# Kernel tuning notes

Hardware: AMD Instinct MI355X
Metric: run time of the kernel (lower is better)

The kernel has to match this reference:

```python
"""Hybrid bidirectional diffusion / flow-matching backbone over latent tokens with a context prefix.

Inputs:
  x      (BATCH, SEQ, D_MODEL)      noisy latent tokens, flattened grid, row = t // GRID_W, col = t % GRID_W
  c      (BATCH, D_MODEL)           per-sample conditioning (timestep + pooled condition)
  ctx    (BATCH, CTX_LEN, D_MODEL)  context tokens (un-noised prefix, no positions)
  c_ctx  (D_MODEL,)                 learned modulation vector for context tokens
  plus per-layer parameters (stacked per mixer type).
Layer i uses mixer (i mod 3): 0 = Fourier token mixing, 1 = bidirectional mLSTM, 2 = grouped-query
attention with 2-D axial rotary positions. Each layer: RMSNorm -> adaLN shift/scale -> mixer branch
(gated by SiLU path) -> out projection -> adaLN-gated residual add. Output: final RMSNorm of the
latent stream, shape (BATCH, SEQ, D_MODEL).
"""
import functools
import jax, jax.numpy as jnp
from jax import lax

D_MODEL = 2048
BATCH = 16
SEQ = 2048
DEPTH = 4

GRID_W = 64
CTX_LEN = 256
N_MIXERS = 3
EPS = 1e-6

F_GROUPS = 4
M_HEADS = 8
M_DQK = D_MODEL // (2 * M_HEADS)
M_DV = D_MODEL // M_HEADS
M_QK = M_HEADS * M_DQK
M_V = M_HEADS * M_DV
M_CHUNK = 64
M_IN = 2 * M_QK + 3 * M_V + 4 * M_HEADS
A_HEADS = 16
A_KV = 4
A_HD = 128
A_GROUP = A_HEADS // A_KV
A_Q = A_HEADS * A_HD
A_KVW = A_KV * A_HD
A_IN = 2 * A_Q + 2 * A_KVW
A_BLOCK = 128
A_ROT_AXIS = A_HD // 2
ROPE_THETA = 10000.0

N_FNET = (DEPTH + 2) // 3
N_MLSTM = (DEPTH + 1) // 3
N_ATTN = DEPTH // 3


def _rmsnorm(x, g):
    x32 = x.astype(jnp.float32)
    y = x32 * lax.rsqrt(jnp.mean(x32 * x32, axis=-1, keepdims=True) + EPS)
    return (y * g.astype(jnp.float32)).astype(x.dtype)


def _fourier_mix(h):
    B, T, D = h.shape
    hg = h.astype(jnp.float32).reshape(B, T, F_GROUPS, D // F_GROUPS)
    y = jnp.fft.fft2(hg, axes=(1, 3), norm='ortho').real
    return y.reshape(B, T, D).astype(h.dtype)


def _fnet_branch(h, w_gate, w_out):
    return (_fourier_mix(h) * jax.nn.silu(h @ w_gate)) @ w_out


def _mlstm_chunk(carry, xs, emit):
    C, n, m = carry
    q, k, v, ig, lf = xs
    L = lf.shape[-1]
    b = jnp.cumsum(lf, axis=-1)
    b_end = b[..., -1]
    g = b_end[..., None] - b + ig
    m_new = jnp.maximum(b_end + m, jnp.max(g, axis=-1))
    w = jnp.exp(g - m_new[..., None])
    decay = jnp.exp(b_end + m - m_new)
    C_new = decay[..., None, None] * C + jnp.einsum('bhsd,bhse->bhde', k * w[..., None], v)
    n_new = decay[..., None] * n + jnp.einsum('bhs,bhsd->bhd', w, k)
    if not emit:
        return (C_new, n_new, m_new), None
    order = jnp.tril(jnp.ones((L, L), dtype=bool))
    dmat = jnp.where(order, b[..., :, None] - b[..., None, :] + ig[..., None, :], -jnp.inf)
    inter = b + m[..., None]
    m_t = jnp.maximum(inter, jnp.max(dmat, axis=-1))
    s = jnp.einsum('bhtd,bhsd->bhts', q, k) * jnp.exp(dmat - m_t[..., None])
    a = jnp.exp(inter - m_t)
    num = a[..., None] * jnp.einsum('bhtd,bhde->bhte', q, C) + jnp.einsum('bhts,bhse->bhte', s, v)
    den = a * jnp.einsum('bhtd,bhd->bht', q, n) + jnp.sum(s, axis=-1)
    h = num / jnp.maximum(jnp.abs(den), jnp.exp(-m_t))[..., None]
    return (C_new, n_new, m_new), h


def _mlstm_scan(q, k, v, ig, lf, state, emit):
    B, NH, T, _ = q.shape
    nc = T // M_CHUNK

    def to_chunks(a):
        a = a.reshape(a.shape[:2] + (nc, M_CHUNK) + a.shape[3:])
        return jnp.moveaxis(a, 2, 0)

    xs = (to_chunks(q), to_chunks(k), to_chunks(v), to_chunks(ig), to_chunks(lf))
    state, h = lax.scan(functools.partial(_mlstm_chunk, emit=emit), state, xs)
    if emit:
        h = jnp.moveaxis(h, 0, 2).reshape(B, NH, T, M_DV)
    return state, h


def _mlstm_bidir(q, k, v, ig_f, lf_f, ig_b, lf_b, st_f, st_b, emit):
    st_f, h_f = _mlstm_scan(q, k, v, ig_f, lf_f, st_f, emit)
    flip = lambda a: jnp.flip(a, axis=2)
    st_b, h_b = _mlstm_scan(flip(q), flip(k), flip(v), flip(ig_b), flip(lf_b), st_b, emit)
    h = (h_f + flip(h_b)) if emit else None
    return st_f, st_b, h


def _mlstm_branch(h_lat, h_ctx, w_in, b_gate, hn, w_out, ctx_out):
    f32 = jnp.float32
    idx = [M_QK, 2 * M_QK, 2 * M_QK + M_V, 2 * M_QK + 2 * M_V, 2 * M_QK + 2 * M_V + 4 * M_HEADS]

    def project(h):
        B, T, _ = h.shape
        q, k, v, o, g, z = jnp.split(h @ w_in, idx, axis=-1)
        heads = lambda a, d: a.reshape(B, T, M_HEADS, d).transpose(0, 2, 1, 3).astype(f32)
        q = heads(q, M_DQK) * (M_DQK ** -0.5)
        k = heads(k, M_DQK)
        v = heads(v, M_DV)
        g = (g.astype(f32) + b_gate.astype(f32)).reshape(B, T, 4, M_HEADS).transpose(2, 0, 3, 1)
        ig_f, fg_f, ig_b, fg_b = g[0], g[1], g[2], g[3]
        scan_in = (q, k, v, ig_f, jax.nn.log_sigmoid(fg_f), ig_b, jax.nn.log_sigmoid(fg_b))
        return scan_in, o, z

    def finish(h, o, z):
        B, _, T, _ = h.shape
        h = h.transpose(0, 2, 1, 3)
        y = jax.nn.sigmoid(o.astype(f32)).reshape(B, T, M_HEADS, M_DV) * h
        y = _rmsnorm(y, hn.reshape(M_HEADS, M_DV)).reshape(B, T, M_V).astype(z.dtype)
        return (y * jax.nn.silu(z)) @ w_out

    B = h_ctx.shape[0]
    zero = (jnp.zeros((B, M_HEADS, M_DQK, M_DV), f32), jnp.zeros((B, M_HEADS, M_DQK), f32),
            jnp.zeros((B, M_HEADS), f32))
    ctx_in, o_c, z_c = project(h_ctx)
    st_f, st_b, h_c = _mlstm_bidir(*ctx_in, zero, zero, emit=ctx_out)
    lat_in, o_x, z_x = project(h_lat)
    _, _, h_x = _mlstm_bidir(*lat_in, st_f, st_b, emit=True)
    y_lat = finish(h_x, o_x, z_x)
    y_ctx = finish(h_c, o_c, z_c) if ctx_out else None
    return y_lat, y_ctx


def _rope_tables(T):
    rows = T // GRID_W
    r = jnp.repeat(jnp.arange(rows), GRID_W).astype(jnp.float32)
    col = jnp.tile(jnp.arange(GRID_W), rows).astype(jnp.float32)
    freqs = ROPE_THETA ** (-jnp.arange(0, A_ROT_AXIS, 2, dtype=jnp.float32) / A_ROT_AXIS)
    ang = jnp.concatenate([r[:, None] * freqs, col[:, None] * freqs], axis=-1)
    return jnp.cos(ang), jnp.sin(ang)


def _rope(x, cos, sin):
    x32 = x.astype(jnp.float32).reshape(x.shape[:-1] + (A_HD // 2, 2))
    x0, x1 = x32[..., 0], x32[..., 1]
    c = cos[None, :, None, :]
    s = sin[None, :, None, :]
    out = jnp.stack([x0 * c - x1 * s, x0 * s + x1 * c], axis=-1).reshape(x.shape)
    return out.astype(x.dtype)


def _attend(q, k, v):
    B, Tq = q.shape[:2]
    nb = Tq // A_BLOCK
    qb = jnp.moveaxis(q.reshape((B, nb, A_BLOCK) + q.shape[2:]), 1, 0)

    def one(qblk):
        s = jnp.einsum('bqkgd,bskd->bkgqs', qblk, k).astype(jnp.float32) * (A_HD ** -0.5)
        p = jax.nn.softmax(s, axis=-1).astype(v.dtype)
        return jnp.einsum('bkgqs,bskd->bqkgd', p, v)

    o = lax.map(one, qb)
    return jnp.moveaxis(o, 0, 1).reshape(B, Tq, A_Q)


def _attn_branch(h_lat, h_ctx, w_in, qn, kn, w_out, ctx_out):
    def project(h):
        B, T, _ = h.shape
        q, k, v, z = jnp.split(h @ w_in, [A_Q, A_Q + A_KVW, A_Q + 2 * A_KVW], axis=-1)
        q = _rmsnorm(q.reshape(B, T, A_HEADS, A_HD), qn)
        k = _rmsnorm(k.reshape(B, T, A_KV, A_HD), kn)
        v = v.reshape(B, T, A_KV, A_HD)
        return q, k, v, z

    group = lambda q: q.reshape(q.shape[:2] + (A_KV, A_GROUP, A_HD))
    qc, kc, vc, zc = project(h_ctx)
    qx, kx, vx, zx = project(h_lat)
    cos, sin = _rope_tables(h_lat.shape[1])
    qx = _rope(qx, cos, sin)
    kx = _rope(kx, cos, sin)
    k_all = jnp.concatenate([kx, kc], axis=1)
    v_all = jnp.concatenate([vx, vc], axis=1)
    y_lat = (_attend(group(qx), k_all, v_all) * jax.nn.silu(zx)) @ w_out
    y_ctx = ((_attend(group(qc), kc, vc) * jax.nn.silu(zc)) @ w_out) if ctx_out else None
    return y_lat, y_ctx


def setup_inputs(seed: int = 0) -> dict:
    key = jax.random.key(seed)
    ks = jax.random.split(key, 20)
    D = D_MODEL
    nrm = lambda k, shape, s: jax.random.normal(k, shape, jnp.float32) * s
    f_bias = jnp.linspace(3.0, 6.0, M_HEADS, dtype=jnp.float32)
    base = jnp.stack([jnp.zeros_like(f_bias), f_bias, jnp.zeros_like(f_bias), f_bias])
    b_gate = (base[None] + nrm(ks[11], (N_MLSTM, 4, M_HEADS), 0.1)).reshape(N_MLSTM, 4 * M_HEADS)
    return {
        'x': nrm(ks[0], (BATCH, SEQ, D), 1.0),
        'c': nrm(ks[1], (BATCH, D), 1.0),
        'ctx': nrm(ks[2], (BATCH, CTX_LEN, D), 1.0),
        'c_ctx': nrm(ks[3], (D,), 1.0),
        'ada_w': nrm(ks[4], (DEPTH, D, 3 * D), 0.5 * D ** -0.5),
        'ada_b': nrm(ks[5], (DEPTH, 3 * D), 0.01),
        'norm_g': 1.0 + nrm(ks[6], (DEPTH, D), 0.02),
        'fnet_w_gate': nrm(ks[7], (N_FNET, D, D), D ** -0.5),
        'fnet_w_out': nrm(ks[8], (N_FNET, D, D), D ** -0.5),
        'mlstm_w_in': nrm(ks[9], (N_MLSTM, D, M_IN), D ** -0.5),
        'mlstm_b_gate': b_gate,
        'mlstm_hn': 1.0 + nrm(ks[12], (N_MLSTM, M_V), 0.02),
        'mlstm_w_out': nrm(ks[13], (N_MLSTM, M_V, D), M_V ** -0.5),
        'attn_w_in': nrm(ks[14], (N_ATTN, D, A_IN), D ** -0.5),
        'attn_qn': 1.0 + nrm(ks[15], (N_ATTN, A_HD), 0.02),
        'attn_kn': 1.0 + nrm(ks[16], (N_ATTN, A_HD), 0.02),
        'attn_w_out': nrm(ks[17], (N_ATTN, A_Q, D), A_Q ** -0.5),
        'final_g': 1.0 + nrm(ks[18], (D,), 0.02),
    }


def reference(x, c, ctx, c_ctx, ada_w, ada_b, norm_g, fnet_w_gate, fnet_w_out, mlstm_w_in,
              mlstm_b_gate, mlstm_hn, mlstm_w_out, attn_w_in, attn_qn, attn_kn, attn_w_out, final_g):
    sc = jax.nn.silu(c)
    sc_ctx = jax.nn.silu(c_ctx)
    for i in range(DEPTH):
        kind = i % N_MIXERS
        j = i // N_MIXERS
        ctx_out = i != DEPTH - 1
        shift, scale, gate = jnp.split(sc @ ada_w[i] + ada_b[i], 3, axis=-1)
        hx = _rmsnorm(x, norm_g[i]) * (1.0 + scale[:, None]) + shift[:, None]
        hc = None
        if ctx_out or kind != 0:
            shift_c, scale_c, gate_c = jnp.split(sc_ctx @ ada_w[i] + ada_b[i], 3, axis=-1)
            hc = _rmsnorm(ctx, norm_g[i]) * (1.0 + scale_c) + shift_c
        if kind == 0:
            y_x = _fnet_branch(hx, fnet_w_gate[j], fnet_w_out[j])
            y_c = _fnet_branch(hc, fnet_w_gate[j], fnet_w_out[j]) if ctx_out else None
        elif kind == 1:
            y_x, y_c = _mlstm_branch(hx, hc, mlstm_w_in[j], mlstm_b_gate[j], mlstm_hn[j],
                                     mlstm_w_out[j], ctx_out)
        else:
            y_x, y_c = _attn_branch(hx, hc, attn_w_in[j], attn_qn[j], attn_kn[j],
                                    attn_w_out[j], ctx_out)
        x = x + gate[:, None] * y_x
        if ctx_out:
            ctx = ctx + gate_c * y_c
    return _rmsnorm(x, final_g)
```

## Files before the change

kernel.hip:

```cpp
#include <hip/hip_runtime.h>
#include <hip/hip_cooperative_groups.h>
#include <cstdio>
#include <cstdint>
namespace cg = cooperative_groups;

#define LAS __attribute__((address_space(3)))
#define DI __device__ __forceinline__
typedef unsigned short bf16_t;
typedef short bf16x8 __attribute__((ext_vector_type(8)));
typedef short s16x4 __attribute__((ext_vector_type(4)));
typedef float f32x2 __attribute__((ext_vector_type(2)));
typedef float f32x4 __attribute__((ext_vector_type(4)));
typedef float f32x16 __attribute__((ext_vector_type(16)));
typedef unsigned u32x2 __attribute__((ext_vector_type(2)));
typedef unsigned u32x4 __attribute__((ext_vector_type(4)));
typedef __bf16 bf16v2 __attribute__((ext_vector_type(2)));

constexpr int DM = 2048, NB = 16, TL = 2048, TC = 256, TB = TL + TC, NTOK = NB * TB;
constexpr int NWAVES = 8, NTHREADS = 512;
constexpr float EPS = 1e-6f;
constexpr int MOD_LD = 3 * DM;
constexpr int M_WA_ROWS = 6400, M_WB_ROWS = 3072;
constexpr size_t MiB = 1u << 20;
constexpr size_t WS_SCR_ = 301 * MiB;
constexpr size_t WS_MOD = 0;
constexpr size_t MOD_BYTES = (size_t)4 * 17 * MOD_LD * 4;
constexpr size_t WS_BAR = 1792 * 1024, ZERO_BYTES = 2 * MiB;
constexpr size_t WS_MODI = WS_SCR_ + 700 * MiB, MODI_BYTES = (size_t)4 * 17 * MOD_LD * 8;
constexpr float MODI_SCALE = 1073741824.f, MODI_INV = 9.313225746154785e-10f;
constexpr size_t WS_WFG = 2 * MiB, WS_WFO = 18 * MiB, WS_WMA = 34 * MiB, WS_WMB = 59 * MiB, WS_WMO = 71 * MiB, WS_WAI = 79 * MiB, WS_WAO = 99 * MiB;
constexpr size_t WS_DC = 107 * MiB, WS_DT = 108 * MiB, WS_DT2 = 124 * MiB, WS_CTXS = 125 * MiB, WS_H = 157 * MiB, WS_SCR = 301 * MiB;
constexpr size_t WS_END = 1024 * MiB;
constexpr size_t F_G = 0, F_PQX = 144 * MiB, F_PQC = 400 * MiB, F_A1 = 432 * MiB, F_NYQ = 496 * MiB;
constexpr size_t M_Q = 0, M_K = 72 * MiB, M_KVT = 144 * MiB, M_G32 = 360 * MiB, M_HF = 365 * MiB, M_HB = 509 * MiB, M_SO = 0, M_SZ = 144 * MiB;
constexpr size_t A_Q = 0, A_K = 144 * MiB, A_V = 180 * MiB, A_SZ = 216 * MiB;
static_assert(WS_SCR + M_HB + 144 * MiB <= WS_END, "ws map");
constexpr int LDS_BYTES = 152576 + 1024;

DI unsigned pk2(float a, float b) { f32x2 v = {a, b}; return __builtin_bit_cast(unsigned, __builtin_convertvector(v, bf16v2)); }
DI float bf_lo(unsigned w) { return __uint_as_float(w << 16); }
DI float bf_hi(unsigned w) { return __uint_as_float(w & 0xffff0000u); }
DI float wave_sum(float v) {
#pragma unroll
    for (int o = 1; o < 64; o <<= 1) v += __shfl_xor(v, o);
    return v;
}
DI int otid(int wv) { int t; asm volatile("v_mbcnt_lo_u32_b32 %0, -1, 0\n\tv_mbcnt_hi_u32_b32 %0, -1, %0" : "=v"(t)); return wv * 64 + t; }
DI float siluf(float x) { return x / (1.f + __expf(-x)); }
DI float sigmf(float x) { return 1.f / (1.f + __expf(-x)); }
DI void st_bf16x8(bf16_t* p, f32x4 a, f32x4 b) { u32x4 w = {pk2(a[0], a[1]), pk2(a[2], a[3]), pk2(b[0], b[1]), pk2(b[2], b[3])}; *(u32x4*)p = w; }
DI void ld_bf16x8(const bf16_t* p, f32x4& a, f32x4& b) { const u32x4 w = *(const u32x4*)p; a = (f32x4){bf_lo(w.x), bf_hi(w.x), bf_lo(w.y), bf_hi(w.y)}; b = (f32x4){bf_lo(w.z), bf_hi(w.z), bf_lo(w.w), bf_hi(w.w)}; }

DI f32x4 ldmod4(const long long* p) { return (f32x4){(float)p[0] * MODI_INV, (float)p[1] * MODI_INV, (float)p[2] * MODI_INV, (float)p[3] * MODI_INV}; }

struct Args { const float* in[18]; float* out; unsigned char* ws; int ph_lo, ph_hi; };

#define XB_TMO      128
#define XB_XCNT(j)  (256  + 64 * (j))
#define XB_XSUB(j)  (1280 + 64 * (j))
#define XB_XGEN(j)  (2304 + 64 * (j))
#define XB_TOP      3328
#define XB_TOPGEN   3392
#define XCD_BAR_WORDS 3456
#define XB_SPIN_CAP (1u << 18)

__device__ __forceinline__ unsigned xb_ld(unsigned* p)              { return __hip_atomic_load(p, __ATOMIC_RELAXED, __HIP_MEMORY_SCOPE_AGENT); }
// ... 59 lines not shown
namespace pg8 {
constexpr int BM = 256, BK = 64, HALF = 128, HTB = HALF * BK * 2, NXCD = 8;
DI int lds_byte(int r, int c) { const int st = (r >> 4) * 2 + (c >> 5), rr = r & 15, cc = c & 31, ob = rr * 64 + cc * 2; return st * 1024 + (ob ^ (((ob >> 9) & 1) << 5)); }
DI void stage_rc(int b, int& R, int& C) { const int st = b / 1024, sb = b % 1024, swz = sb ^ (((sb >> 9) & 1) << 5); R = (st >> 1) * 16 + swz / 64; C = (st & 1) * 32 + (swz % 64) / 2; }
DI int perm32(int rho) { const int n = rho >> 4, i = rho & 15; return 8 * (i >> 2) + 4 * n + (i & 3); }
struct Unit { const char* a; const char* b; int i0, i1, i2; };
DI int xcd_remap(int L, int total) { const int q = total / NXCD, r = total % NXCD, xcd = L % NXCD, off = L / NXCD; return (xcd < r ? xcd * (q + 1) : r * (q + 1) + (xcd - r) * q) + off; }

template <class Desc, class Epi>
DI void gemm_phase(LAS unsigned char* lds, const Desc& D, const Epi& E, int wv) {
    const int tid = otid(wv), wid = __builtin_amdgcn_readfirstlane(tid >> 6), lane = tid & 63, wr = wid >> 2, wc = wid & 3, fr = lane & 15, fq = lane >> 4;
    const int G = gridDim.x, c = blockIdx.x, total = D.total;
    const int K = D.K, nt = K / BK;
    unsigned voffA[2], voffB[2];
#pragma unroll
    for (int i = 0; i < 2; ++i) { int R, C; stage_rc(tid * 16 + i * 8192, R, C); const int Rb = (R & ~31) + perm32(R & 31);
        voffA[i] = (unsigned)(R * D.lda + C) * 2u; voffB[i] = (unsigned)(Rb * D.ldb + C) * 2u; }
    const size_t kstep = (size_t)(BK * 2);
    const size_t hstepA = (size_t)HALF * D.lda * 2, hstepB = (size_t)HALF * D.ldb * 2;
    const unsigned ldsw = (unsigned)wid * 1024u;
    const int aoff = lds_byte(wr * 64 + fr, fq * 8), boff = lds_byte(wc * 32 + fr, fq * 8);
#define PG8_SA(b, h) (((b) * 2 + (h)) * HTB)
#define PG8_SB(b, h) ((4 + (b) * 2 + (h)) * HTB)
#define PG8_STAGE(bufoff, gbase, voff) do { _Pragma("unroll") for (int _i = 0; _i < 2; ++_i) \
        __builtin_amdgcn_global_load_lds((const unsigned*)((const char*)(gbase) + (voff)[_i]), (LAS unsigned*)(lds + (bufoff) + ldsw + _i * 8192), 16, 0, 0); } while (0)
#define PG8_LDA(dst, b, h) do { _Pragma("unroll") for (int m = 0; m < 4; ++m) _Pragma("unroll") for (int k = 0; k < 2; ++k) dst[m][k] = *(const LAS bf16x8*)(lds + PG8_SA(b, h) + aoff + m * 2048 + k * 1024); } while (0)
#define PG8_LDB(dst, b, h) do { _Pragma("unroll") for (int n = 0; n < 2; ++n) _Pragma("unroll") for (int k = 0; k < 2; ++k) dst[n][k] = *(const LAS bf16x8*)(lds + PG8_SB(b, h) + boff + n * 2048 + k * 1024); } while (0)
#define PG8_MMA(ai, bj, At, Bt) do { __builtin_amdgcn_s_setprio(1); _Pragma("unroll") for (int m = 0; m < 4; ++m) _Pragma("unroll") for (int n = 0; n < 2; ++n) _Pragma("unroll") for (int k = 0; k < 2; ++k) \
        acc[ai][bj][m][n] = __builtin_amdgcn_mfma_f32_16x16x32_bf16(Bt[n][k], At[m][k], acc[ai][bj][m][n], 0, 0, 0); __builtin_amdgcn_s_setprio(0); } while (0)
#define PG8_WAIT_V(n) asm volatile("s_waitcnt vmcnt(" #n ")" ::: "memory")
#define PG8_WAIT_L(n) asm volatile("s_waitcnt lgkmcnt(" #n ")" ::: "memory")
#define PG8_BAR __builtin_amdgcn_s_barrier()
#define PG8_SCHED __builtin_amdgcn_sched_barrier(0)
    if (c >= total) return;
    Unit cur = D.unit(xcd_remap(c, total)), nxt = cur; int ui = 0;
    f32x4 acc[2][2][4][2];
#pragma unroll
    for (int a = 0; a < 2; ++a)
#pragma unroll
        for (int b = 0; b < 2; ++b)
#pragma unroll
            for (int m = 0; m < 4; ++m)
#pragma unroll
                for (int n = 0; n < 2; ++n) acc[a][b][m][n] = (f32x4){0.f, 0.f, 0.f, 0.f};
    bf16x8 At[4][2], B0[2][2], B1[2][2];
    const char* cA = cur.a; const char* cB = cur.b;
    PG8_STAGE(PG8_SB(0, 0), cB, voffB); PG8_STAGE(PG8_SB(0, 1), cB + hstepB, voffB); PG8_STAGE(PG8_SA(0, 0), cA, voffA); PG8_STAGE(PG8_SA(0, 1), cA + hstepA, voffA);
    if (wr == 1) PG8_BAR;
    PG8_WAIT_V(2); PG8_BAR;
    PG8_STAGE(PG8_SB(1, 0), cB + kstep, voffB); PG8_STAGE(PG8_SA(1, 0), cA + kstep, voffA); PG8_STAGE(PG8_SB(1, 1), cB + hstepB + kstep, voffB);
    PG8_WAIT_V(6); PG8_BAR;
    for (;;) {
        const long Ln = (long)(ui + 1) * G + c;
        const bool has_next = Ln < total;
        if (has_next) nxt = D.unit(xcd_remap((int)Ln, total));
        const char* nA = has_next ? nxt.a : cA; const char* nB = has_next ? nxt.b : cB;
        for (int t = 0; t < nt; t += 2) {
            const bool last = (t == nt - 2);
            const char* a1 = cA + (size_t)(t + 1) * kstep;
            const char* a2 = last ? nA : cA + (size_t)(t + 2) * kstep; const char* b2 = last ? nB : cB + (size_t)(t + 2) * kstep;
            const char* a3 = a2 + kstep; const char* b3 = b2 + kstep;
            PG8_LDB(B0, 0, 0); PG8_LDB(B1, 0, 1); PG8_SCHED; PG8_LDA(At, 0, 0); PG8_STAGE(PG8_SA(1, 1), a1 + hstepA, voffA);
            PG8_WAIT_V(8); PG8_WAIT_L(0); PG8_BAR; PG8_MMA(0, 0, At, B0); PG8_MMA(0, 1, At, B1); PG8_BAR; PG8_SCHED;
            PG8_LDA(At, 0, 1); PG8_STAGE(PG8_SB(0, 0), b2, voffB); PG8_STAGE(PG8_SB(0, 1), b2 + hstepB, voffB); PG8_STAGE(PG8_SA(0, 0), a2, voffA);
            PG8_WAIT_V(8); PG8_WAIT_L(0); PG8_BAR; PG8_MMA(1, 0, At, B0); PG8_MMA(1, 1, At, B1); PG8_BAR; PG8_SCHED;
            PG8_LDB(B0, 1, 0); PG8_LDB(B1, 1, 1); PG8_SCHED; PG8_LDA(At, 1, 0); PG8_STAGE(PG8_SA(0, 1), a2 + hstepA, voffA);
            PG8_WAIT_V(8); PG8_WAIT_L(0); PG8_BAR; PG8_MMA(0, 0, At, B0); PG8_MMA(0, 1, At, B1); PG8_BAR; PG8_SCHED;
            PG8_LDA(At, 1, 1); PG8_STAGE(PG8_SB(1, 0), b3, voffB); PG8_STAGE(PG8_SB(1, 1), b3 + hstepB, voffB); PG8_STAGE(PG8_SA(1, 0), a3, voffA);
            PG8_WAIT_V(8); PG8_WAIT_L(0); PG8_BAR; PG8_MMA(1, 0, At, B0); PG8_MMA(1, 1, At, B1); PG8_BAR; PG8_SCHED;
        }
        if (wr == 0) PG8_BAR;
        {
            const int le = otid(wv) & 63, fre = le & 15, fqe = le >> 4;
#pragma unroll
            for (int ai = 0; ai < 2; ++ai)
#pragma unroll
                for (int m = 0; m < 4; ++m)
#pragma unroll
                    for (int bj = 0; bj < 2; ++bj)
                        E(cur, ai * HALF + wr * 64 + m * 16 + fre, bj * HALF + wc * 32 + 8 * fqe, acc[ai][bj][m][0], acc[ai][bj][m][1]);
        }
        if (!has_next) break;
#pragma unroll
        for (int a = 0; a < 2; ++a)
#pragma unroll
            for (int b = 0; b < 2; ++b)
#pragma unroll
                for (int m = 0; m < 4; ++m)
// ... 140 lines not shown
        const int b = r0 / TB, t = r0 % TB;
        if (latonly && t >= TL) continue;
        const float* mr = mod + (size_t)(t < TL ? b : 16) * MOD_LD;
        f32x4 v[2][4][2];
#pragma unroll
        for (int k = 0; k < 2; ++k) {
            const int r = r0 + k;
            if (layer == 0) {
                const float* xr = xrow_in(A, r);
#pragma unroll
                for (int j = 0; j < 4; ++j) { const f32x4* p = (const f32x4*)(xr + 512 * j + 8 * lane); v[k][j][0] = p[0]; v[k][j][1] = p[1]; }
            } else {
#pragma unroll
                for (int j = 0; j < 4; ++j) ld_bf16x8(XB + (size_t)r * DM + 512 * j + 8 * lane, v[k][j][0], v[k][j][1]);
            }
        }
#pragma unroll
        for (int k = 0; k < 2; ++k) {
            const int r = r0 + k; float ss = 0.f;
#pragma unroll
            for (int j = 0; j < 4; ++j)
#pragma unroll
                for (int q = 0; q < 4; ++q) ss += v[k][j][0][q] * v[k][j][0][q] + v[k][j][1][q] * v[k][j][1][q];
            const float rs = 1.0f / sqrtf(wave_sum(ss) * (1.f / DM) + EPS);
#pragma unroll
            for (int j = 0; j < 4; ++j) { const int c0 = 512 * j + 8 * lane; f32x4 o[2];
#pragma unroll
                for (int h = 0; h < 2; ++h) { const f32x4 g4 = *(const f32x4*)(ng + c0 + 4 * h), sh = *(const f32x4*)(mr + c0 + 4 * h), sc = *(const f32x4*)(mr + DM + c0 + 4 * h);
                    o[h] = (v[k][j][h] * rs) * g4 * (sc + 1.0f) + sh; }
                st_bf16x8(H + (size_t)r * DM + c0, o[0], o[1]); }
        }
    }
}
DI void final_norm_phase(const Args& A, const float* src_override, int wv) {
    const int tid = otid(wv), lane = tid & 63, wave = tid >> 6, G = gridDim.x;
    const float* fg = A.in[17];
    for (int r0 = (blockIdx.x * NWAVES + wave) * 2; r0 < NB * TL; r0 += G * NWAVES * 2) {
        f32x4 v[2][4][2];
#pragma unroll
        for (int k = 0; k < 2; ++k) { const float* xr = (src_override ? src_override : (const float*)A.out) + (size_t)(r0 + k) * DM;
#pragma unroll
            for (int j = 0; j < 4; ++j) { const f32x4* p = (const f32x4*)(xr + 512 * j + 8 * lane); v[k][j][0] = p[0]; v[k][j][1] = p[1]; } }
#pragma unroll
        for (int k = 0; k < 2; ++k) { float* orow = A.out + (size_t)(r0 + k) * DM; float ss = 0.f;
#pragma unroll
            for (int j = 0; j < 4; ++j)
#pragma unroll
                for (int q = 0; q < 4; ++q) ss += v[k][j][0][q] * v[k][j][0][q] + v[k][j][1][q] * v[k][j][1][q];
            const float rs = 1.0f / sqrtf(wave_sum(ss) * (1.f / DM) + EPS);
#pragma unroll
            for (int j = 0; j < 4; ++j) { const int c0 = 512 * j + 8 * lane;
#pragma unroll
                for (int h = 0; h < 2; ++h) { const f32x4 g4 = *(const f32x4*)(fg + c0 + 4 * h); *(f32x4*)(orow + c0 + 4 * h) = (v[k][j][h] * rs) * g4; } }
        }
    }
}

struct DescPlain {
    const bf16_t* A; const bf16_t* B; int nN; bool latonly; int lda, ldb, K, total;
    DI void init(const bf16_t* A_, const bf16_t* B_, int nN_, bool lat) { A = A_; B = B_; nN = nN_; latonly = lat; lda = DM; ldb = DM; K = DM; total = (lat ? 128 : 144) * nN_; }
    DI pg8::Unit unit(int idx) const {
        const int nMt = latonly ? 128 : 144, nig = 8 * nN, gid = idx / nig, fm = gid * 8, gsz = (nMt - fm) < 8 ? (nMt - fm) : 8;
        const int pmi = fm + (idx % nig) % gsz, pn = (idx % nig) / gsz, pm = latonly ? (pmi / 8) * 9 + (pmi % 8) : pmi;
        pg8::Unit u; u.a = (const char*)(A + (size_t)pm * 256 * DM); u.b = (const char*)(B + (size_t)pn * 256 * DM); u.i0 = pm; u.i1 = pn; u.i2 = 0; return u;
    }
};
struct DescChan {
    const bf16_t* DC; const bf16_t* H; int lda, ldb, K, total;
    DI void init(const bf16_t* DC_, const bf16_t* H_, bool lat) { DC = DC_; H = H_; lda = 512; ldb = DM; K = 512; total = lat ? 2048 : 2304; }
    DI pg8::Unit unit(int idx) const {
        pg8::Unit u; int b, g, mt, nt, toff;
        if (idx < 2048) { mt = idx % 4; nt = (idx / 4) % 8; g = (idx / 32) % 4; b = idx / 128; toff = nt * 256; u.i2 = nt; }
        else { const int j = idx - 2048; mt = j % 4; g = (j / 4) % 4; b = j / 16; toff = TL; u.i2 = 8; }
        u.a = (const char*)(DC + (size_t)mt * 256 * 512); u.b = (const char*)(H + ((size_t)b * TB + toff) * DM + g * 512); u.i0 = b * 4 + g; u.i1 = mt; return u;
    }
};
struct DescT {
    const bf16_t* DT; const bf16_t* PQ; int nMt; int lda, ldb, K, total;
    DI void init(const bf16_t* DT_, const bf16_t* PQ_, int ld, int Kd, int coff, int nMt_) { DT = DT_ + coff; PQ = PQ_ + coff; nMt = nMt_; lda = ld; ldb = ld; K = Kd; total = NB * nMt_ * 8; }
    DI pg8::Unit unit(int idx) const {
        const int mt = idx % nMt, nt = (idx / nMt) % 8, b = idx / (nMt * 8);
        pg8::Unit u; u.a = (const char*)(DT + (size_t)mt * 256 * lda); u.b = (const char*)(PQ + ((size_t)b * DM + nt * 256) * ldb); u.i0 = b; u.i1 = mt; u.i2 = nt; return u;
    }
};

DI void resid_store(const Args& A, int layer, int pm, int row_l, int col, const float* modl, f32x4 v0, f32x4 v1) {
    const int b = pm / 9, tt = pm % 9;
    const float* gp = modl + (size_t)(tt < 8 ? b : 16) * MOD_LD + 2 * DM + col;
    const f32x4 g0 = *(const f32x4*)gp, g1 = *(const f32x4*)(gp + 4);
    bf16_t* XB = (bf16_t*)A.out;
    const size_t roff = ((size_t)pm * 256 + row_l) * DM + col;
    f32x4 x0, x1;
    if (layer == 0) {
        const float* src = (tt < 8) ? A.in[0] + ((size_t)b * TL + tt * 256 + row_l) * DM + col : A.in[2] + ((size_t)b * TC + row_l) * DM + col;
        x0 = *(const f32x4*)src; x1 = *(const f32x4*)(src + 4);
    } else ld_bf16x8(XB + roff, x0, x1);
    x0 = x0 + g0 * v0; x1 = x1 + g1 * v1;
    if (layer == 3) { float* dst = (float*)(A.ws + WS_SCR + F_PQX) + ((size_t)b * TL + tt * 256 + row_l) * DM + col; *(f32x4*)dst = x0; *(f32x4*)(dst + 4) = x1; }
    else st_bf16x8(XB + roff, x0, x1);
}

DI void fnet_layer(const Args& A, LAS unsigned char* lds, const XcdBarrier& gbar, int layer, int j, bool latonly, int wv) {
    unsigned char* ws = A.ws;
    const bf16_t* H = (const bf16_t*)(ws + WS_H); bf16_t* U = (bf16_t*)(ws + WS_H);
    bf16_t* Gt = (bf16_t*)(ws + WS_SCR + F_G); bf16_t* PQX = (bf16_t*)(ws + WS_SCR + F_PQX); bf16_t* PQC = (bf16_t*)(ws + WS_SCR + F_PQC);
    norm_phase(A, layer, latonly, wv);
    xcd_barrier(gbar, wv);
    {
        DescPlain D; D.init(H, (const bf16_t*)(ws + WS_WFG) + (size_t)j * DM * DM, 8, latonly);
        auto E = [=](const pg8::Unit& u, int row_l, int col_l, f32x4 v0, f32x4 v1) {
            f32x4 a, b;
#pragma unroll
            for (int q = 0; q < 4; ++q) { a[q] = siluf(v0[q]); b[q] = siluf(v1[q]); }
            st_bf16x8(Gt + ((size_t)u.i0 * 256 + row_l) * DM + u.i1 * 256 + col_l, a, b);
        };
        pg8::gemm_phase(lds, D, E, wv);
    }
    {
        DescChan D; D.init((const bf16_t*)(ws + WS_DC), H, latonly);
        auto E = [=](const pg8::Unit& u, int row_l, int col_l, f32x4 v0, f32x4 v1) {
            const int b = u.i0 >> 2, g = u.i0 & 3, mt = u.i1, half = mt >> 1, ch = g * 512 + (mt & 1) * 256 + row_l;
            bf16_t* dst = (u.i2 < 8) ? PQX + ((size_t)b * DM + ch) * 4096 + half * 2048 + u.i2 * 256 + col_l
                                     : PQC + ((size_t)b * DM + ch) * 512 + half * 256 + col_l;
            st_bf16x8(dst, v0, v1);
        };
        pg8::gemm_phase(lds, D, E, wv);
    }
    xcd_barrier(gbar, wv);
    bf16_t* A1 = (bf16_t*)(ws + WS_SCR + F_A1); float* NYQ = (float*)(ws + WS_SCR + F_NYQ);
    {
        const int tid = otid(wv), lane = tid & 63;
        for (int rr0 = (blockIdx.x * NWAVES + wv) * 4; rr0 < NB * DM; rr0 += gridDim.x * NWAVES * 4) {
            u32x4 raw[4][4];
#pragma unroll
            for (int k = 0; k < 4; ++k)
#pragma unroll
                for (int q = 0; q < 4; ++q) raw[k][q] = *(const u32x4*)(PQX + (size_t)(rr0 + k) * 4096 + (q * 64 + lane) * 8);
#pragma unroll
            for (int k = 0; k < 4; ++k) { float acc = 0.f;
#pragma unroll
                for (int q = 0; q < 4; ++q) { const u32x4 w = raw[k][q]; acc += (bf_lo(w.x) - bf_hi(w.x)) + (bf_lo(w.y) - bf_hi(w.y)) + (bf_lo(w.z) - bf_hi(w.z)) + (bf_lo(w.w) - bf_hi(w.w)); }
                acc = wave_sum(acc);
                if (lane == 0) NYQ[rr0 + k] = acc * 0.022097086912079608f; }
        }
    }
    {
        DescT D; D.init((const bf16_t*)(ws + WS_DT), PQX, 4096, 2048, 0, 4);
        auto E = [=](const pg8::Unit& u, int row_l, int col_l, f32x4 v0, f32x4 v1) {
            st_bf16x8(A1 + ((size_t)u.i0 * 1024 + u.i1 * 256 + row_l) * DM + u.i2 * 256 + col_l, v0, v1);
        };
        pg8::gemm_phase(lds, D, E, wv);
    }
    xcd_barrier(gbar, wv);
    {
        DescT D; D.init((const bf16_t*)(ws + WS_DT), PQX, 4096, 2048, 2048, 4);
        auto E = [=](const pg8::Unit& u, int row_l, int col_l, f32x4 v0, f32x4 v1) {
            const int k = u.i1 * 256 + row_l, col = u.i2 * 256 + col_l;
            f32x4 a0, a1; ld_bf16x8(A1 + ((size_t)u.i0 * 1024 + k) * DM + col, a0, a1);
            const size_t off = ((size_t)u.i0 * TB + k) * DM + col;
            f32x4 g0, g1; ld_bf16x8(Gt + off, g0, g1);
            st_bf16x8(U + off, (a0 + v0) * g0, (a1 + v1) * g1);
            const size_t off2 = ((size_t)u.i0 * TB + (k == 0 ? 1024 : TL - k)) * DM + col;
            ld_bf16x8(Gt + off2, g0, g1);
            if (k == 0) { const float* nq = NYQ + (size_t)u.i0 * DM + col; a0 = *(const f32x4*)nq; a1 = *(const f32x4*)(nq + 4); v0 = (f32x4){0.f, 0.f, 0.f, 0.f}; v1 = v0; }
            st_bf16x8(U + off2, (a0 - v0) * g0, (a1 - v1) * g1);
        };
        pg8::gemm_phase(lds, D, E, wv);
    }
    if (!latonly) {
        DescT D; D.init((const bf16_t*)(ws + WS_DT2), PQC, 512, 512, 0, 1);
        auto E = [=](const pg8::Unit& u, int row_l, int col_l, f32x4 v0, f32x4 v1) {
            const size_t off = ((size_t)u.i0 * TB + TL + row_l) * DM + u.i2 * 256 + col_l;
            f32x4 g0, g1; ld_bf16x8(Gt + off, g0, g1);
            st_bf16x8(U + off, v0 * g0, v1 * g1);
        };
        pg8::gemm_phase(lds, D, E, wv);
    }
    xcd_barrier(gbar, wv);
    {
        DescPlain D; D.init(U, (const bf16_t*)(ws + WS_WFO) + (size_t)j * DM * DM, 8, latonly);
        const float* modl = (const float*)(ws + WS_MOD) + (size_t)layer * 17 * MOD_LD;
        auto E = [=](const pg8::Unit& u, int row_l, int col_l, f32x4 v0, f32x4 v1) { resid_store(A, layer, u.i0, row_l, u.i1 * 256 + col_l, modl, v0, v1); };
        pg8::gemm_phase(lds, D, E, wv);
    }
    xcd_barrier(gbar, wv);
}


namespace att {
constexpr int D = 128, NW = 8, QBLK = 32, KVBLK = 64;
constexpr float SCALE = 0.088388347648318440f;
constexpr float THR = 8.f;
constexpr int LDQ = 2048, LDK = 512;
constexpr size_t SHM_V = KVBLK * D * 2, SHM_K = KVBLK * D * 2;
typedef float f32x8 __attribute__((ext_vector_type(8)));
#define KSWZ(row, colB) ((row) * 256 + ((colB) ^ (((row) & 7) << 4)))
#define SBAR() __builtin_amdgcn_sched_barrier(0)
DI int crow(int r, int hi) { return (r & 3) + 8 * (r >> 2) + 4 * hi; }
// ... 207 lines not shown
                st_bf16x8(SZ + row * 2048 + (pn - 12) * 256 + col_l, a, b); }
        };
        pg8::gemm_phase(lds, D, E, wv);
    }
    xcd_barrier(gbar, wv);
    qknorm_phase(A, lds, wv);
    xcd_barrier(gbar, wv);
    {
        const int G = gridDim.x, c = blockIdx.x;
        for (long L = c; L < 2048; L += G) {
            const int u = pg8::xcd_remap((int)L, 2048);
            const int b = u / 128, rem = u % 128, kvh = rem / 32, g = (rem / 8) % 4, qb = rem % 8, h = kvh * 4 + g;
            const size_t qoff = ((size_t)b * TB + qb * 256) * 2048 + h * 128, koff = ((size_t)b * TB) * 512 + kvh * 128;
            att::attn_dense_body(Q + qoff, Kb + koff, Vb + koff, SZ + qoff, U + qoff, TB, lds_gen, wv);
        }
        for (int u = c; u < 256; u += G) {
            const int b = u / 16, h = u % 16, kvh = h / 4;
            const size_t qoff = ((size_t)b * TB + TL) * 2048 + h * 128, koff = ((size_t)b * TB + TL) * 512 + kvh * 128;
            att::attn_dense_body(Q + qoff, Kb + koff, Vb + koff, SZ + qoff, U + qoff, TC, lds_gen, wv);
        }
    }
    xcd_barrier(gbar, wv);
    {
        DescPlain D; D.init(U, (const bf16_t*)(ws + WS_WAO), 8, false);
        const float* modl = (const float*)(ws + WS_MOD) + (size_t)layer * 17 * MOD_LD;
        auto E = [=](const pg8::Unit& u, int row_l, int col_l, f32x4 v0, f32x4 v1) { resid_store(A, layer, u.i0, row_l, u.i1 * 256 + col_l, modl, v0, v1); };
        pg8::gemm_phase(lds, D, E, wv);
    }
    xcd_barrier(gbar, wv);
}


struct DescM1 {
    const bf16_t* H; const bf16_t* WA; const bf16_t* WB; int lda, ldb, K, total;
    DI void init(const bf16_t* H_, const bf16_t* WA_, const bf16_t* WB_) { H = H_; WA = WA_; WB = WB_; lda = DM; ldb = DM; K = DM; total = 144 * 9 + 12 * 144; }
    DI pg8::Unit unit(int idx) const {
        pg8::Unit u;
        if (idx < 1296) { const int nig = 72, gid = idx / nig, pm = gid * 8 + (idx % nig) % 8, pn = (idx % nig) / 8;
            u.a = (const char*)(H + (size_t)pm * 256 * DM); u.b = (const char*)(WA + (size_t)pn * 256 * DM); u.i0 = pm; u.i1 = pn; u.i2 = 0; }
        else { const int j = idx - 1296, mt = j % 12, nt = j / 12;
            u.a = (const char*)(WB + (size_t)mt * 256 * DM); u.b = (const char*)(H + (size_t)nt * 256 * DM); u.i0 = mt; u.i1 = nt; u.i2 = 1; }
        return u;
    }
};
namespace ml {
#define MFMA32(a, b, c) __builtin_amdgcn_mfma_f32_32x32x16_bf16((a), (b), (c), 0, 0, 0)
#define LFENCE() asm volatile("s_waitcnt lgkmcnt(0)" ::: "memory")
DI float dot2_bf16(unsigned a, unsigned b, float c) { asm("v_dot2c_f32_bf16 %0, %1, %2" : "+v"(c) : "v"(a), "v"(b)); return c; }
#define DOT2(a, b, c) dot2_bf16((a), (b), (c))
DI int crow(int reg, int h) { return (reg & 3) + 8 * (reg >> 2) + 4 * h; }
DI bf16x8 ldperm(const bf16_t* p) { const s16x4 lo = *(const s16x4*)p, hi = *(const s16x4*)(p + 8); return __builtin_shufflevector(lo, hi, 0, 1, 2, 3, 4, 5, 6, 7); }
DI bf16x8 pack_step(const f32x16& x, int s) { u32x4 p = {pk2(x[8 * s], x[8 * s + 1]), pk2(x[8 * s + 2], x[8 * s + 3]), pk2(x[8 * s + 4], x[8 * s + 5]), pk2(x[8 * s + 6], x[8 * s + 7])}; return __builtin_bit_cast(bf16x8, p); }
DI float bfs(short h) { return __uint_as_float(((unsigned)(unsigned short)h) << 16); }

constexpr int SC_Q = 0, SC_K = 16384, SC_KT = 32768, SC_BUF = 49152, SC_WAVE = 2 * SC_BUF, SC_WAVE_BYTES = 6656;
DI bf16x8 ldsfrag(const LAS unsigned char* buf, unsigned o) { const s16x4 lo = *(const LAS s16x4*)(buf + o), hi = *(const LAS s16x4*)(buf + (o ^ 16u)); return __builtin_shufflevector(lo, hi, 0, 1, 2, 3, 4, 5, 6, 7); }
DI void scan_phase(const Args& A, LAS unsigned char* lds, int wv) {
    const int wave = wv;
    LAS float* wl = (LAS float*)(lds + SC_WAVE + wave * SC_WAVE_BYTES);
    LAS unsigned* nbp = (LAS unsigned*)(lds + SC_WAVE + wave * SC_WAVE_BYTES + 2048);
    LAS unsigned* wbp = nbp + 64;
    LAS unsigned char* hst = lds + SC_WAVE + wave * SC_WAVE_BYTES + 2560;
    unsigned char* ws = A.ws;
    const bf16_t* Qg = (const bf16_t*)(ws + WS_SCR + M_Q); const bf16_t* Kg = (const bf16_t*)(ws + WS_SCR + M_K); const bf16_t* KVT = (const bf16_t*)(ws + WS_SCR + M_KVT);
    const float* G32 = (const float*)(ws + WS_SCR + M_G32); const float* bg = A.in[10];
#define SC_POS0(j) (dir == 0 ? ((j) < 4 ? TL + 64 * (j) : 64 * ((j) - 4)) : ((j) < 4 ? TL + 64 * (3 - (j)) : 64 * (35 - (j))))
// ... 234 lines not shown
    }
    xcd_barrier(gbar, wv);
    mlstm_finish_phase(A, wv);
    xcd_barrier(gbar, wv);
    {
        DescPlain D; D.init(U, (const bf16_t*)(ws + WS_WMO), 8, false);
        const float* modl = (const float*)(ws + WS_MOD) + (size_t)layer * 17 * MOD_LD;
        auto E = [=](const pg8::Unit& u, int row_l, int col_l, f32x4 v0, f32x4 v1) { resid_store(A, layer, u.i0, row_l, u.i1 * 256 + col_l, modl, v0, v1); };
        pg8::gemm_phase(lds, D, E, wv);
    }
    xcd_barrier(gbar, wv);
}

__global__ void __launch_bounds__(NTHREADS, 2) fwd_megakernel(Args A) {
    extern __shared__ __attribute__((aligned(16))) unsigned char lds_raw[];
    LAS unsigned char* lds = (LAS unsigned char*)lds_raw;
    cg::grid_group grid = cg::this_grid();
    const int wv = __builtin_amdgcn_readfirstlane(threadIdx.x >> 6);
    volatile LAS unsigned* bst = (volatile LAS unsigned*)(lds + 152576);
    if (otid(wv) < 2) bst[otid(wv)] = 0u;
    __syncthreads();
    const XcdBarrier gbar = xcd_barrier_post((unsigned*)(A.ws + WS_BAR), bst, wv);
    prep_phase(A, lds, wv);
    grid.sync();
    {
        const long long* mi = (const long long*)(A.ws + WS_MODI); float* mf = (float*)(A.ws + WS_MOD);
        for (int i = blockIdx.x * NTHREADS + otid(wv); i < 4 * 17 * MOD_LD; i += gridDim.x * NTHREADS) mf[i] = (float)mi[i] * MODI_INV;
    }
    xcd_barrier(gbar, wv);
    fnet_layer(A, lds, gbar, 0, 0, false, wv);
    mlstm_layer(A, lds, gbar, 1, wv);
    attn_layer(A, lds, (char*)lds_raw, gbar, 2, wv);
    fnet_layer(A, lds, gbar, 3, 1, true, wv);
    final_norm_phase(A, (const float*)(A.ws + WS_SCR + F_PQX), wv);
}

extern "C" void kernel_launch(void* const* d_in, const int* in_sizes, int n_in, void* d_out, int out_size, void* d_ws, size_t ws_size, hipStream_t stream) {
    static int grid = 0;
    if (grid == 0) {
        if (n_in != 18 || ws_size < WS_END) { fprintf(stderr, "kernel_launch: unexpected n_in %d / ws_size %zu (need %zu)\n", n_in, ws_size, (size_t)WS_END); grid = -1; return; }
        int dev = 0, cus = 0, per_cu = 0;
        hipGetDevice(&dev);
        hipDeviceGetAttribute(&cus, hipDeviceAttributeMultiprocessorCount, dev);
        if (hipFuncSetAttribute((const void*)fwd_megakernel, hipFuncAttributeMaxDynamicSharedMemorySize, LDS_BYTES) != hipSuccess) { fprintf(stderr, "kernel_launch: hipFuncSetAttribute failed\n"); grid = -1; return; }
        if (hipOccupancyMaxActiveBlocksPerMultiprocessor(&per_cu, (const void*)fwd_megakernel, NTHREADS, LDS_BYTES) != hipSuccess || per_cu < 1) { fprintf(stderr, "kernel_launch: occupancy query failed (%d)\n", per_cu); per_cu = 1; }
        (void)hipGetLastError();
        grid = cus * per_cu;
        fprintf(stderr, "kernel_launch: grid %d (cus %d x %d)\n", grid, cus, per_cu);
    }
    if (grid < 0) return;
    (void)hipMemsetAsync((char*)d_ws + WS_MOD, 0, ZERO_BYTES, stream);
    (void)hipMemsetAsync((char*)d_ws + WS_MODI, 0, MODI_BYTES, stream);
    Args a{};
    for (int i = 0; i < 18; ++i) a.in[i] = (const float*)d_in[i];
    a.out = (float*)d_out; a.ws = (unsigned char*)d_ws; a.ph_lo = 0; a.ph_hi = 100;
    void* args[] = {&a};
    hipError_t e = hipLaunchCooperativeKernel((const void*)fwd_megakernel, dim3(grid), dim3(NTHREADS), args, LDS_BYTES, stream);
    if (e != hipSuccess) fprintf(stderr, "kernel_launch: cooperative launch failed: %s (grid %d)\n", hipGetErrorString(e), grid);
}
```

Measured before the change: 6.931 ms.

## Merge two Fourier DFT GEMM passes into one scheduled phase, drop barrier

The two column-half DFT GEMM passes of the Fourier mixer become a single phase whose work units are scheduled in pairs. The first-half unit is issued one grid-stride round before its matching second-half unit, so the intermediate A1 write is expected to land before it is read. This removes one grid-wide barrier and the separate Nyquist buffer, since the Nyquist row is now written directly into U during the reduction. The last-layer residual is also stored as bf16 instead of fp32, which halves the traffic into the final norm but adds rounding. The ordering between paired units relies on scheduling rather than a barrier, so it could race.

```diff
diff --git a/kernel.hip b/kernel.hip
--- a/kernel.hip
+++ b/kernel.hip
@@ -31,7 +31,7 @@
 constexpr size_t WS_WFG = 2 * MiB, WS_WFO = 18 * MiB, WS_WMA = 34 * MiB, WS_WMB = 59 * MiB, WS_WMO = 71 * MiB, WS_WAI = 79 * MiB, WS_WAO = 99 * MiB;
 constexpr size_t WS_DC = 107 * MiB, WS_DT = 108 * MiB, WS_DT2 = 124 * MiB, WS_CTXS = 125 * MiB, WS_H = 157 * MiB, WS_SCR = 301 * MiB;
 constexpr size_t WS_END = 1024 * MiB;
-constexpr size_t F_G = 0, F_PQX = 144 * MiB, F_PQC = 400 * MiB, F_A1 = 432 * MiB, F_NYQ = 496 * MiB;
+constexpr size_t F_G = 0, F_PQX = 144 * MiB, F_PQC = 400 * MiB, F_A1 = 432 * MiB;
 constexpr size_t M_Q = 0, M_K = 72 * MiB, M_KVT = 144 * MiB, M_G32 = 360 * MiB, M_HF = 365 * MiB, M_HB = 509 * MiB, M_SO = 0, M_SZ = 144 * MiB;
 constexpr size_t A_Q = 0, A_K = 144 * MiB, A_V = 180 * MiB, A_SZ = 216 * MiB;
 static_assert(WS_SCR + M_HB + 144 * MiB <= WS_END, "ws map");
@@ -157,8 +157,10 @@
 #define PG8_WAIT_L(n) asm volatile("s_waitcnt lgkmcnt(" #n ")" ::: "memory")
 #define PG8_BAR __builtin_amdgcn_s_barrier()
 #define PG8_SCHED __builtin_amdgcn_sched_barrier(0)
-    if (c >= total) return;
-    Unit cur = D.unit(xcd_remap(c, total)), nxt = cur; int ui = 0;
+    if constexpr (Desc::RAW) { if (!D.valid(c, G)) return; } else { if (c >= total) return; }
+    Unit cur, nxt; int ui = 0;
+    if constexpr (Desc::RAW) cur = D.unit(c, G); else cur = D.unit(xcd_remap(c, total));
+    nxt = cur;
     f32x4 acc[2][2][4][2];
 #pragma unroll
     for (int a = 0; a < 2; ++a)
@@ -177,8 +179,9 @@
     PG8_WAIT_V(6); PG8_BAR;
     for (;;) {
         const long Ln = (long)(ui + 1) * G + c;
-        const bool has_next = Ln < total;
-        if (has_next) nxt = D.unit(xcd_remap((int)Ln, total));
+        bool has_next;
+        if constexpr (Desc::RAW) { has_next = D.valid((int)Ln, G); if (has_next) nxt = D.unit((int)Ln, G); }
+        else { has_next = Ln < total; if (has_next) nxt = D.unit(xcd_remap((int)Ln, total)); }
         const char* nA = has_next ? nxt.a : cA; const char* nB = has_next ? nxt.b : cB;
         for (int t = 0; t < nt; t += 2) {
             const bool last = (t == nt - 2);
@@ -385,15 +388,15 @@
         }
     }
 }
-DI void final_norm_phase(const Args& A, const float* src_override, int wv) {
+DI void final_norm_phase(const Args& A, const bf16_t* src, int wv) {
     const int tid = otid(wv), lane = tid & 63, wave = tid >> 6, G = gridDim.x;
     const float* fg = A.in[17];
     for (int r0 = (blockIdx.x * NWAVES + wave) * 2; r0 < NB * TL; r0 += G * NWAVES * 2) {
         f32x4 v[2][4][2];
 #pragma unroll
-        for (int k = 0; k < 2; ++k) { const float* xr = (src_override ? src_override : (const float*)A.out) + (size_t)(r0 + k) * DM;
-#pragma unroll
-            for (int j = 0; j < 4; ++j) { const f32x4* p = (const f32x4*)(xr + 512 * j + 8 * lane); v[k][j][0] = p[0]; v[k][j][1] = p[1]; } }
+        for (int k = 0; k < 2; ++k)
+#pragma unroll
+            for (int j = 0; j < 4; ++j) ld_bf16x8(src + (size_t)(r0 + k) * DM + 512 * j + 8 * lane, v[k][j][0], v[k][j][1]);
 #pragma unroll
         for (int k = 0; k < 2; ++k) { float* orow = A.out + (size_t)(r0 + k) * DM; float ss = 0.f;
 #pragma unroll
@@ -410,6 +413,7 @@
 }
 
 struct DescPlain {
+    static constexpr bool RAW = false;
     const bf16_t* A; const bf16_t* B; int nN; bool latonly; int lda, ldb, K, total;
     DI void init(const bf16_t* A_, const bf16_t* B_, int nN_, bool lat) { A = A_; B = B_; nN = nN_; latonly = lat; lda = DM; ldb = DM; K = DM; total = (lat ? 128 : 144) * nN_; }
     DI pg8::Unit unit(int idx) const {
@@ -419,6 +423,7 @@
     }
 };
 struct DescChan {
+    static constexpr bool RAW = false;
     const bf16_t* DC; const bf16_t* H; int lda, ldb, K, total;
     DI void init(const bf16_t* DC_, const bf16_t* H_, bool lat) { DC = DC_; H = H_; lda = 512; ldb = DM; K = 512; total = lat ? 2048 : 2304; }
     DI pg8::Unit unit(int idx) const {
@@ -429,11 +434,24 @@
     }
 };
 struct DescT {
+    static constexpr bool RAW = false;
     const bf16_t* DT; const bf16_t* PQ; int nMt; int lda, ldb, K, total;
     DI void init(const bf16_t* DT_, const bf16_t* PQ_, int ld, int Kd, int coff, int nMt_) { DT = DT_ + coff; PQ = PQ_ + coff; nMt = nMt_; lda = ld; ldb = ld; K = Kd; total = NB * nMt_ * 8; }
     DI pg8::Unit unit(int idx) const {
         const int mt = idx % nMt, nt = (idx / nMt) % 8, b = idx / (nMt * 8);
         pg8::Unit u; u.a = (const char*)(DT + (size_t)mt * 256 * lda); u.b = (const char*)(PQ + ((size_t)b * DM + nt * 256) * ldb); u.i0 = b; u.i1 = mt; u.i2 = nt; return u;
+    }
+};
+
+struct DescT2 {
+    static constexpr bool RAW = true;
+    const bf16_t* DT; const bf16_t* PQ; int lda, ldb, K, total;
+    DI void init(const bf16_t* DT_, const bf16_t* PQ_) { DT = DT_; PQ = PQ_; lda = 4096; ldb = 4096; K = 2048; total = 2 * NB * 4 * 8; }
+    DI bool valid(int L, int G) const { return ((L / G) >> 1) * G + (L % G) < NB * 4 * 8; }
+    DI pg8::Unit unit(int L, int G) const {
+        const int i = L / G, pair = (i >> 1) * G + (L % G), part = i & 1;
+        const int mt = pair % 4, nt = (pair / 4) % 8, b = pair / 32, coff = part * 2048;
+        pg8::Unit u; u.a = (const char*)(DT + (size_t)mt * 256 * 4096 + coff); u.b = (const char*)(PQ + ((size_t)b * DM + nt * 256) * 4096 + coff); u.i0 = b; u.i1 = mt; u.i2 = part * 8 + nt; return u;
     }
 };
 
@@ -449,7 +467,7 @@
         x0 = *(const f32x4*)src; x1 = *(const f32x4*)(src + 4);
     } else ld_bf16x8(XB + roff, x0, x1);
     x0 = x0 + g0 * v0; x1 = x1 + g1 * v1;
-    if (layer == 3) { float* dst = (float*)(A.ws + WS_SCR + F_PQX) + ((size_t)b * TL + tt * 256 + row_l) * DM + col; *(f32x4*)dst = x0; *(f32x4*)(dst + 4) = x1; }
+    if (layer == 3) st_bf16x8((bf16_t*)(A.ws + WS_SCR + F_PQX) + ((size_t)b * TL + tt * 256 + row_l) * DM + col, x0, x1);
     else st_bf16x8(XB + roff, x0, x1);
 }
 
@@ -480,7 +498,7 @@
         pg8::gemm_phase(lds, D, E, wv);
     }
     xcd_barrier(gbar, wv);
-    bf16_t* A1 = (bf16_t*)(ws + WS_SCR + F_A1); float* NYQ = (float*)(ws + WS_SCR + F_NYQ);
+    bf16_t* A1 = (bf16_t*)(ws + WS_SCR + F_A1);
     {
         const int tid = otid(wv), lane = tid & 63;
         for (int rr0 = (blockIdx.x * NWAVES + wv) * 4; rr0 < NB * DM; rr0 += gridDim.x * NWAVES * 4) {
@@ -494,29 +512,21 @@
 #pragma unroll
                 for (int q = 0; q < 4; ++q) { const u32x4 w = raw[k][q]; acc += (bf_lo(w.x) - bf_hi(w.x)) + (bf_lo(w.y) - bf_hi(w.y)) + (bf_lo(w.z) - bf_hi(w.z)) + (bf_lo(w.w) - bf_hi(w.w)); }
                 acc = wave_sum(acc);
-                if (lane == 0) NYQ[rr0 + k] = acc * 0.022097086912079608f; }
-        }
-    }
-    {
-        DescT D; D.init((const bf16_t*)(ws + WS_DT), PQX, 4096, 2048, 0, 4);
+                if (lane == 0) { const int rr = rr0 + k; const size_t off = ((size_t)(rr >> 11) * TB + 1024) * DM + (rr & 2047);
+                    U[off] = (bf16_t)(pk2(acc * 0.022097086912079608f * __uint_as_float((unsigned)Gt[off] << 16), 0.f) & 0xffffu); } }
+        }
+    }
+    {
+        DescT2 D; D.init((const bf16_t*)(ws + WS_DT), PQX);
         auto E = [=](const pg8::Unit& u, int row_l, int col_l, f32x4 v0, f32x4 v1) {
-            st_bf16x8(A1 + ((size_t)u.i0 * 1024 + u.i1 * 256 + row_l) * DM + u.i2 * 256 + col_l, v0, v1);
-        };
-        pg8::gemm_phase(lds, D, E, wv);
-    }
-    xcd_barrier(gbar, wv);
-    {
-        DescT D; D.init((const bf16_t*)(ws + WS_DT), PQX, 4096, 2048, 2048, 4);
-        auto E = [=](const pg8::Unit& u, int row_l, int col_l, f32x4 v0, f32x4 v1) {
-            const int k = u.i1 * 256 + row_l, col = u.i2 * 256 + col_l;
-            f32x4 a0, a1; ld_bf16x8(A1 + ((size_t)u.i0 * 1024 + k) * DM + col, a0, a1);
+            const int k = u.i1 * 256 + row_l, col = (u.i2 & 7) * 256 + col_l;
+            bf16_t* ap = A1 + ((size_t)u.i0 * 1024 + k) * DM + col;
+            if (u.i2 < 8) { st_bf16x8(ap, v0, v1); return; }
+            f32x4 a0, a1; ld_bf16x8(ap, a0, a1);
             const size_t off = ((size_t)u.i0 * TB + k) * DM + col;
             f32x4 g0, g1; ld_bf16x8(Gt + off, g0, g1);
             st_bf16x8(U + off, (a0 + v0) * g0, (a1 + v1) * g1);
-            const size_t off2 = ((size_t)u.i0 * TB + (k == 0 ? 1024 : TL - k)) * DM + col;
-            ld_bf16x8(Gt + off2, g0, g1);
-            if (k == 0) { const float* nq = NYQ + (size_t)u.i0 * DM + col; a0 = *(const f32x4*)nq; a1 = *(const f32x4*)(nq + 4); v0 = (f32x4){0.f, 0.f, 0.f, 0.f}; v1 = v0; }
-            st_bf16x8(U + off2, (a0 - v0) * g0, (a1 - v1) * g1);
+            if (k != 0) { const size_t off2 = ((size_t)u.i0 * TB + (TL - k)) * DM + col; ld_bf16x8(Gt + off2, g0, g1); st_bf16x8(U + off2, (a0 - v0) * g0, (a1 - v1) * g1); }
         };
         pg8::gemm_phase(lds, D, E, wv);
     }
@@ -790,6 +800,7 @@
 
 
 struct DescM1 {
+    static constexpr bool RAW = false;
     const bf16_t* H; const bf16_t* WA; const bf16_t* WB; int lda, ldb, K, total;
     DI void init(const bf16_t* H_, const bf16_t* WA_, const bf16_t* WB_) { H = H_; WA = WA_; WB = WB_; lda = DM; ldb = DM; K = DM; total = 144 * 9 + 12 * 144; }
     DI pg8::Unit unit(int idx) const {
@@ -1090,7 +1101,7 @@
     mlstm_layer(A, lds, gbar, 1, wv);
     attn_layer(A, lds, (char*)lds_raw, gbar, 2, wv);
     fnet_layer(A, lds, gbar, 3, 1, true, wv);
-    final_norm_phase(A, (const float*)(A.ws + WS_SCR + F_PQX), wv);
+    final_norm_phase(A, (const bf16_t*)(A.ws + WS_SCR + F_PQX), wv);
 }
 
 extern "C" void kernel_launch(void* const* d_in, const int* in_sizes, int n_in, void* d_out, int out_size, void* d_ws, size_t ws_size, hipStream_t stream) {
```

Result: no change. 6.900 ms (-0.4%).
